# Performance work log

Hardware: AMD Instinct MI355X
Metric: run time of the kernel (lower is better)

The kernel has to match this reference:

```python
"""Bidirectional hybrid encoder block: parallel differential-attention and multi-head latent attention branches, each with a SiLU gate path, merged by input-dependent per-channel sigmoid gates and one output projection.

Inputs:
  x          (BATCH, SEQ, D_MODEL) float32 residual stream
  positions  (BATCH, SEQ) int32 token positions (used by ALiBi distances and the decoupled rotary key)
  per-layer parameters stacked along a leading DEPTH axis, plus the final RMSNorm gain.
Output:
  (BATCH, SEQ, D_MODEL)
"""
import math
import jax, jax.numpy as jnp
from jax import lax
import numpy as np

D_MODEL = 2048
BATCH = 4
SEQ = 4096
DEPTH = 1

A_HEADS = 8
A_HEAD_DIM = 64
A_V_DIM = 2 * A_HEAD_DIM
A_WIDTH = A_HEADS * A_V_DIM
B_HEADS = 8
B_Q_LORA = 512
B_KV_LORA = 512
B_NOPE = 128
B_ROPE = 64
B_V_DIM = 128
B_WIDTH = B_HEADS * B_V_DIM
N_BRANCH = 2

ROPE_THETA = 10000.0
NORM_EPS = 1e-6
SUBLN_EPS = 1e-5
Q_BLOCK = 128

A_Q_COLS = A_HEADS * 2 * A_HEAD_DIM
A_K_COLS = A_HEADS * 2 * A_HEAD_DIM
A_V_COLS = A_WIDTH
A_G_COLS = A_WIDTH
B_CQ_COLS = B_Q_LORA
B_CKV_COLS = B_KV_LORA
B_KR_COLS = B_ROPE
B_G_COLS = B_WIDTH
MERGE_COLS = N_BRANCH * D_MODEL
_SIZES = [A_Q_COLS, A_K_COLS, A_V_COLS, A_G_COLS, B_CQ_COLS, B_CKV_COLS, B_KR_COLS, B_G_COLS, MERGE_COLS]
IN_COLS = sum(_SIZES)
SPLIT_POINTS = [int(v) for v in np.cumsum(_SIZES)[:-1]]


def _rmsnorm(x, g, eps=NORM_EPS):
    xf = x.astype(jnp.float32)
    y = xf * lax.rsqrt(jnp.mean(xf * xf, axis=-1, keepdims=True) + eps)
    return y.astype(x.dtype) * g


def _lambda_init(layer_idx):
    return 0.8 - 0.6 * math.exp(-0.3 * layer_idx)


def _alibi_slopes(n_heads):
    return jnp.asarray([2.0 ** (-8.0 * (h + 1) / n_heads) for h in range(n_heads)], dtype=jnp.float32)


def _rope_cos_sin(pos):
    half = B_ROPE // 2
    inv = ROPE_THETA ** (-jnp.arange(half, dtype=jnp.float32) / half)
    ang = pos.astype(jnp.float32)[..., None] * inv
    return jnp.cos(ang), jnp.sin(ang)


def _apply_rope(t, cos, sin):
    half = t.shape[-1] // 2
    t1 = t[..., :half].astype(jnp.float32)
    t2 = t[..., half:].astype(jnp.float32)
    out = jnp.concatenate([t1 * cos - t2 * sin, t1 * sin + t2 * cos], axis=-1)
    return out.astype(t.dtype)


def _to_blocks(t):
    b, s = t.shape[0], t.shape[1]
    nb = s // Q_BLOCK
    return t.reshape(b, nb, Q_BLOCK, *t.shape[2:]).swapaxes(0, 1)


def _from_blocks(t):
    nb, b = t.shape[0], t.shape[1]
    return t.swapaxes(0, 1).reshape(b, nb * Q_BLOCK, *t.shape[3:])


def _diff_attention(q1, q2, k1, k2, v, pos_f, lam, slopes):
    scale = A_HEAD_DIM ** -0.5

    def one_block(args):
        qb1, qb2, pb = args
        dist = jnp.abs(pb[:, :, None] - pos_f[:, None, :])
        bias = -slopes[None, :, None, None] * dist[:, None]
        s1 = jnp.einsum('bqhd,bkhd->bhqk', qb1, k1).astype(jnp.float32) * scale + bias
        s2 = jnp.einsum('bqhd,bkhd->bhqk', qb2, k2).astype(jnp.float32) * scale + bias
        p = jax.nn.softmax(s1, axis=-1) - lam * jax.nn.softmax(s2, axis=-1)
        return jnp.einsum('bhqk,bkhe->bqhe', p.astype(v.dtype), v)

    out = lax.map(one_block, (_to_blocks(q1), _to_blocks(q2), _to_blocks(pos_f)))
    return _from_blocks(out)


def _mla_attention(q_nope, q_rope, k_nope, k_rope, v):
    scale = (B_NOPE + B_ROPE) ** -0.5

    def one_block(args):
        qn, qr = args
        s = (jnp.einsum('bqhd,bkhd->bhqk', qn, k_nope)
             + jnp.einsum('bqhr,bkr->bhqk', qr, k_rope)).astype(jnp.float32) * scale
        p = jax.nn.softmax(s, axis=-1)
        return jnp.einsum('bhqk,bkhe->bqhe', p.astype(v.dtype), v)

    out = lax.map(one_block, (_to_blocks(q_nope), _to_blocks(q_rope)))
    return _from_blocks(out)


def setup_inputs(seed: int = 0) -> dict:
    key = jax.random.key(seed)
    ks = jax.random.split(key, 20)
    f32 = jnp.float32
    nrm = lambda k, shape, fan_in: jax.random.normal(k, shape, f32) * (fan_in ** -0.5)
    gain = lambda k, shape: 1.0 + 0.02 * jax.random.normal(k, shape, f32)
    x = jax.random.normal(ks[0], (BATCH, SEQ, D_MODEL), f32)
    offsets = jax.random.randint(ks[1], (BATCH, 1), 0, 1024, dtype=jnp.int32)
    positions = (jnp.arange(SEQ, dtype=jnp.int32)[None, :] + offsets).astype(jnp.int32)
    return {
        "x": x,
        "positions": positions,
        "norm_g": gain(ks[2], (DEPTH, D_MODEL)),
        "w_in": nrm(ks[3], (DEPTH, D_MODEL, IN_COLS), D_MODEL),
        "lam_q1": 0.1 * jax.random.normal(ks[4], (DEPTH, A_HEAD_DIM), f32),
        "lam_k1": 0.1 * jax.random.normal(ks[5], (DEPTH, A_HEAD_DIM), f32),
        "lam_q2": 0.1 * jax.random.normal(ks[6], (DEPTH, A_HEAD_DIM), f32),
        "lam_k2": 0.1 * jax.random.normal(ks[7], (DEPTH, A_HEAD_DIM), f32),
        "a_subln_g": gain(ks[8], (DEPTH, A_V_DIM)),
        "w_oa": nrm(ks[9], (DEPTH, A_WIDTH, D_MODEL), A_WIDTH),
        "q_norm_g": gain(ks[10], (DEPTH, B_Q_LORA)),
        "w_uq": nrm(ks[11], (DEPTH, B_Q_LORA, B_HEADS * (B_NOPE + B_ROPE)), B_Q_LORA),
        "kv_norm_g": gain(ks[12], (DEPTH, B_KV_LORA)),
        "w_ukv": nrm(ks[13], (DEPTH, B_KV_LORA, B_HEADS * (B_NOPE + B_V_DIM)), B_KV_LORA),
        "w_ob": nrm(ks[14], (DEPTH, B_WIDTH, D_MODEL), B_WIDTH),
        "w_out": nrm(ks[15], (DEPTH, D_MODEL, D_MODEL), D_MODEL),
        "final_g": gain(ks[16], (D_MODEL,)),
    }


def reference(x, positions, norm_g, w_in, lam_q1, lam_k1, lam_q2, lam_k2, a_subln_g, w_oa,
              q_norm_g, w_uq, kv_norm_g, w_ukv, w_ob, w_out, final_g):
    b, s, _ = x.shape
    pos_f = positions.astype(jnp.float32)
    slopes = _alibi_slopes(A_HEADS)
    cos, sin = _rope_cos_sin(positions)
    for layer in range(DEPTH):
        lam_init = _lambda_init(layer)
        h = _rmsnorm(x, norm_g[layer])
        proj = h @ w_in[layer]
        aq, ak, av, ag, cq, ckv, kr, bg, mg = jnp.split(proj, SPLIT_POINTS, axis=-1)

        aq = aq.reshape(b, s, A_HEADS, 2, A_HEAD_DIM)
        ak = ak.reshape(b, s, A_HEADS, 2, A_HEAD_DIM)
        av = av.reshape(b, s, A_HEADS, A_V_DIM)
        lam = (jnp.exp(jnp.sum(lam_q1[layer].astype(jnp.float32) * lam_k1[layer].astype(jnp.float32)))
               - jnp.exp(jnp.sum(lam_q2[layer].astype(jnp.float32) * lam_k2[layer].astype(jnp.float32)))
               + lam_init)
        oa = _diff_attention(aq[..., 0, :], aq[..., 1, :], ak[..., 0, :], ak[..., 1, :], av,
                             pos_f, lam, slopes)
        oa = _rmsnorm(oa, a_subln_g[layer], SUBLN_EPS) * (1.0 - lam_init)
        ya = (oa.reshape(b, s, A_WIDTH) * jax.nn.silu(ag)) @ w_oa[layer]

        q = (_rmsnorm(cq, q_norm_g[layer]) @ w_uq[layer]).reshape(b, s, B_HEADS, B_NOPE + B_ROPE)
        kv = (_rmsnorm(ckv, kv_norm_g[layer]) @ w_ukv[layer]).reshape(b, s, B_HEADS, B_NOPE + B_V_DIM)
        q_nope, q_rope = q[..., :B_NOPE], q[..., B_NOPE:]
        k_nope, vb = kv[..., :B_NOPE], kv[..., B_NOPE:]
        q_rope = _apply_rope(q_rope, cos[:, :, None, :], sin[:, :, None, :])
        k_rope = _apply_rope(kr, cos, sin)
        ob = _mla_attention(q_nope, q_rope, k_nope, k_rope, vb)
        yb = (ob.reshape(b, s, B_WIDTH) * jax.nn.silu(bg)) @ w_ob[layer]

        ga, gb = jnp.split(mg, 2, axis=-1)
        merged = jax.nn.sigmoid(ga) * ya + jax.nn.sigmoid(gb) * yb
        x = x + merged @ w_out[layer]
    return _rmsnorm(x, final_g)
```

## Files before the change

kernel.hip:

```cpp
#include <hip/hip_runtime.h>
#include <cstdio>
#include <cstdint>

#define GAS __attribute__((address_space(1)))
#define LAS __attribute__((address_space(3)))
typedef unsigned short bf16;
typedef short bf16x8 __attribute__((ext_vector_type(8)));
typedef float f32x4 __attribute__((ext_vector_type(4)));
typedef float f32x2 __attribute__((ext_vector_type(2)));
typedef unsigned u32x4 __attribute__((ext_vector_type(4)));
typedef unsigned u32x2 __attribute__((ext_vector_type(2)));

#ifndef MK_N_LAUNCHES
#define MK_N_LAUNCHES 1
#endif
#ifndef NAIVE_P1
#define NAIVE_P1 0
#endif
#ifndef NAIVE_P2
#define NAIVE_P2 0
#endif
#ifndef NAIVE_P3
#define NAIVE_P3 0
#endif
#ifndef NAIVE_P4
#define NAIVE_P4 0
#endif
#ifndef NAIVE_P5
#define NAIVE_P5 0
#endif

constexpr int NB = 4, SEQ = 4096, T = NB * SEQ, DM = 2048;
constexpr int IN_COLS = 10304;
constexpr int OFF_AQ = 0, OFF_AK = 1024, OFF_AV = 2048, OFF_AG = 3072, OFF_CQ = 4096, OFF_CKV = 4608, OFF_KR = 5120, OFF_BG = 5184, OFF_MG = 6208;
constexpr int NP1 = 41 * 256;
constexpr int NQ = 1536, NKV = 2048;
constexpr int NWAVES = 8, NPHASE = 7;
constexpr float NORM_EPS = 1e-6f, SUBLN_EPS = 1e-5f, LAM_INIT = 0.2f;

constexpr size_t MiB = 1u << 20;
constexpr size_t WS_CTL = 0, CTL_ZERO_BYTES = 1 * MiB;
constexpr size_t WS_RSTDX = 1 * MiB;
constexpr size_t WS_SSQQ = WS_RSTDX + 256 * 1024;
constexpr size_t WS_SSQKV = WS_SSQQ + 512 * 1024;
constexpr size_t WS_ROWSS = 3 * MiB;
constexpr size_t WS_CS = 5 * MiB;
constexpr size_t WS_WUQ = 9 * MiB;
constexpr size_t WS_WUKV = 11 * MiB;
constexpr size_t WS_WOAB = 13 * MiB;
constexpr size_t WS_WOUT = 21 * MiB;
constexpr size_t WS_KR = 29 * MiB;
constexpr size_t WS_XB = 32 * MiB;
constexpr size_t WS_KV = WS_XB;
constexpr size_t WS_WIN = 96 * MiB;
constexpr size_t WS_Q = WS_WIN;
constexpr size_t WS_AQ = 144 * MiB, WS_AK = 176 * MiB, WS_AV = 208 * MiB;
constexpr size_t WS_MERGED = WS_AQ;
constexpr size_t WS_CQ = 240 * MiB, WS_CKV = 256 * MiB;
constexpr size_t WS_R = 272 * MiB, WS_SB = 336 * MiB;
constexpr size_t WS_STASH = 400 * MiB;
constexpr size_t WS_END = 432 * MiB;
constexpr size_t DO_ABIN = 0, DO_AGS = 64 * MiB, DO_BGS = 96 * MiB;

constexpr int CW_TMO = 0, CW_CODE = 1, CW_BAR = 4096;

constexpr int RING_BYTES = 131072;
constexpr int LDSCTL_OFF = 150 * 1024, MISC_OFF = LDSCTL_OFF + 320;
constexpr int LDS_BYTES = 154624;

#define RLX_AGENT __ATOMIC_RELAXED, __HIP_MEMORY_SCOPE_AGENT
#define LDS_WAIT() asm volatile("s_waitcnt lgkmcnt(0)" ::: "memory")
#define VM_WAIT() asm volatile("s_waitcnt vmcnt(0)" ::: "memory")
__device__ __forceinline__ unsigned f2bf(float f) { unsigned u = __builtin_bit_cast(unsigned, f); return (u + 0x7fffu + ((u >> 16) & 1u)) >> 16; }
__device__ __forceinline__ unsigned pk2(float lo, float hi) { return f2bf(lo) | (f2bf(hi) << 16); }
__device__ __forceinline__ float bf2f(unsigned short b) { return __builtin_bit_cast(float, (unsigned)b << 16); }
__device__ __forceinline__ float bflo(unsigned w) { return __builtin_bit_cast(float, w << 16); }
__device__ __forceinline__ float bfhi(unsigned w) { return __builtin_bit_cast(float, w & 0xffff0000u); }
__device__ __forceinline__ float silu_f(float v) { return v / (1.f + __expf(-v)); }
__device__ __forceinline__ float sigm_f(float v) { return 1.f / (1.f + __expf(-v)); }
__device__ __forceinline__ int lane_id() { int l; asm volatile("v_mbcnt_lo_u32_b32 %0, -1, 0\n\tv_mbcnt_hi_u32_b32 %0, -1, %0" : "=v"(l)); return l; }
__device__ __forceinline__ float wave_sum(float v) {
#pragma unroll
    for (int o = 1; o < 64; o <<= 1) v += __shfl_xor(v, o);
    return v;
}
__device__ __forceinline__ float wave_max(float v) {
#pragma unroll
    for (int o = 1; o < 64; o <<= 1) v = fmaxf(v, __shfl_xor(v, o));
    return v;
}

#define XB_TMO      128
#define XB_XCNT(j)  (256  + 64 * (j))
#define XB_XSUB(j)  (1280 + 64 * (j))
#define XB_XGEN(j)  (2304 + 64 * (j))
#define XB_TOP      3328
#define XB_TOPGEN   3392
#define XCD_BAR_WORDS 3456
#define XB_SPIN_CAP (1u << 18)
__device__ __forceinline__ unsigned xb_ld(unsigned* p)              { return __hip_atomic_load(p, __ATOMIC_RELAXED, __HIP_MEMORY_SCOPE_AGENT); }
__device__ __forceinline__ unsigned xb_add(unsigned* p, unsigned v) { return __hip_atomic_fetch_add(p, v, __ATOMIC_RELAXED, __HIP_MEMORY_SCOPE_AGENT); }
__device__ __forceinline__ unsigned xb_xcc_id() { return (unsigned)__builtin_amdgcn_s_getreg((3 << 11) | 20) & 0xFu; }
#define XB_SPIN(cond, bar) do { unsigned _sp = 0; while (cond) { __builtin_amdgcn_s_sleep(1); \
    if ((++_sp & 255u) == 0u) { if (xb_ld(&(bar)[XB_TMO])) break; if (_sp > XB_SPIN_CAP) { atomicAdd(&(bar)[XB_TMO], 1u); break; } } } } while (0)
struct XcdBarrier { unsigned* bar; unsigned x; volatile LAS unsigned* st; };
__device__ __forceinline__ XcdBarrier xcd_barrier_post(unsigned* bar, volatile LAS unsigned* st) {
    XcdBarrier b; b.bar = bar; b.x = xb_xcc_id(); b.st = st;
    if (threadIdx.x == 0) (void)xb_add(&bar[XB_XCNT(b.x)], 1u);
    return b;
}
__device__ __forceinline__ void xcd_barrier_complete(unsigned* bar, unsigned x, unsigned& nloc, unsigned& nx) {
    const unsigned G = gridDim.x * gridDim.y * gridDim.z;
    unsigned sum, cnt, mine, sp = 0u;
// ... 34 lines not shown
        }
    }
    __syncthreads();
}

struct Args { const void* in[17]; float* out; unsigned char* ws; int ph_lo, ph_hi, li, pad; };
struct Frame {
    LAS unsigned char* lds;
    volatile LAS unsigned* MISC;
    int wave, vcu, G;
    const void* const* in; float* out; unsigned char* ws;
};
#define IN_X(F)      ((const float*)(F).in[0])
#define IN_POS(F)    ((const int*)(F).in[1])
#define IN_NORMG(F)  ((const float*)(F).in[2])
#define IN_WIN(F)    ((const float*)(F).in[3])
#define IN_LQ1(F)    ((const float*)(F).in[4])
#define IN_LK1(F)    ((const float*)(F).in[5])
#define IN_LQ2(F)    ((const float*)(F).in[6])
#define IN_LK2(F)    ((const float*)(F).in[7])
#define IN_SUBLNG(F) ((const float*)(F).in[8])
#define IN_WOA(F)    ((const float*)(F).in[9])
#define IN_QNG(F)    ((const float*)(F).in[10])
#define IN_WUQ(F)    ((const float*)(F).in[11])
#define IN_KVNG(F)   ((const float*)(F).in[12])
#define IN_WUKV(F)   ((const float*)(F).in[13])
#define IN_WOB(F)    ((const float*)(F).in[14])
#define IN_WOUT(F)   ((const float*)(F).in[15])
#define IN_FINALG(F) ((const float*)(F).in[16])
#define W_CTL(F)    ((unsigned*)((F).ws + WS_CTL))
#define W_RSTDX(F)  ((float*)((F).ws + WS_RSTDX))
#define W_SSQQ(F)   ((float*)((F).ws + WS_SSQQ))
#define W_SSQKV(F)  ((float*)((F).ws + WS_SSQKV))
#define W_ROWSS(F)  ((float*)((F).ws + WS_ROWSS))
#define W_CS(F)     ((f32x2*)((F).ws + WS_CS))
#define W_WIN(F)    ((bf16*)((F).ws + WS_WIN))
#define W_WUQ(F)    ((bf16*)((F).ws + WS_WUQ))
#define W_WUKV(F)   ((bf16*)((F).ws + WS_WUKV))
#define W_WOAB(F)   ((bf16*)((F).ws + WS_WOAB))
#define W_WOUT(F)   ((bf16*)((F).ws + WS_WOUT))
#define W_KR(F)     ((bf16*)((F).ws + WS_KR))
#define W_XB(F)     ((bf16*)((F).ws + WS_XB))
#define W_KV(F)     ((bf16*)((F).ws + WS_KV))
#define W_Q(F)      ((bf16*)((F).ws + WS_Q))
#define W_AQ(F)     ((bf16*)((F).ws + WS_AQ))
#define W_AK(F)     ((bf16*)((F).ws + WS_AK))
#define W_AV(F)     ((bf16*)((F).ws + WS_AV))
#define W_MERGED(F) ((bf16*)((F).ws + WS_MERGED))
#define W_CQ(F)     ((bf16*)((F).ws + WS_CQ))
#define W_CKV(F)    ((bf16*)((F).ws + WS_CKV))
#define W_R(F)      ((bf16*)((F).ws + WS_R))
#define W_SB(F)     ((bf16*)((F).ws + WS_SB))
#define W_STASH(F)  ((float*)((F).ws + WS_STASH))
#define W_ABIN(F)   ((bf16*)((unsigned char*)(F).out + DO_ABIN))
#define W_AGS(F)    ((bf16*)((unsigned char*)(F).out + DO_AGS))
#define W_BGS(F)    ((bf16*)((unsigned char*)(F).out + DO_BGS))

__device__ __forceinline__ int win_src_col(int n) {
    const int t = n >> 8, c = n & 255;
    if (t < 20) return n;
    if (t < 24) return OFF_BG + (n - 5120);
    if (t < 40) { const int j = t - 24; return c < 128 ? OFF_MG + 128 * j + c : OFF_MG + 2048 + 128 * j + (c - 128); }
    if (c < 32) return OFF_KR + c;
    if (c >= 128 && c < 160) return OFF_KR + 32 + (c - 128);
    return -1;
}
__device__ __forceinline__ int wuq_src_col(int n) {
    const int t = n >> 8, c = n & 255;
    if (t < 4) return (2 * t + (c >> 7)) * 192 + (c & 127);
    const int u = t - 4, cc = c & 127, hh = 4 * u + (cc >> 5);
    return hh * 192 + 128 + (c >> 7) * 32 + (cc & 31);
}
__device__ __forceinline__ void p0_transpose_item(const float* W, int ldw, int src0, const float* gain, int k0, bf16* WT, int nrow0, int ldt, int kdst0, LAS float* scr, int lane) {
    if (src0 >= 0) {
#pragma unroll 8
        for (int i = 0; i < 32; ++i) { const int kk = 2 * i + (lane >> 5); float v = W[(size_t)(k0 + kk) * ldw + src0 + (lane & 31)]; if (gain) v *= gain[k0 + kk]; scr[kk * 33 + (lane & 31)] = v; }
    } else {
#pragma unroll 8
        for (int i = 0; i < 32; ++i) { const int kk = 2 * i + (lane >> 5); scr[kk * 33 + (lane & 31)] = 0.f; }
    }
    LDS_WAIT(); asm volatile("" ::: "memory");
    const int c = lane & 7;
#pragma unroll
    for (int j = 0; j < 4; ++j) { const int n = (lane >> 3) + 8 * j; const LAS float* s = scr + (8 * c) * 33 + n;
        u32x4 o; o.x = pk2(s[0 * 33], s[1 * 33]); o.y = pk2(s[2 * 33], s[3 * 33]); o.z = pk2(s[4 * 33], s[5 * 33]); o.w = pk2(s[6 * 33], s[7 * 33]);
        *(u32x4*)(WT + (size_t)(nrow0 + n) * ldt + kdst0 + k0 + 8 * c) = o; }
    LDS_WAIT(); asm volatile("" ::: "memory");
}
__device__ __forceinline__ void p0_prologue(Frame& F) {
    LAS float* scr = (LAS float*)(F.lds + F.wave * 16384);
    const int gw = F.vcu * NWAVES + F.wave, NGW = F.G * NWAVES, lane = lane_id();
    constexpr int I_IN = (DM / 64) * (NP1 / 32), I_UQ = (512 / 64) * (NQ / 32), I_UKV = (512 / 64) * (NKV / 32), I_OA = (1024 / 64) * (DM / 32), I_OUT = (DM / 64) * (DM / 32);
    constexpr int NITEMS = I_IN + I_UQ + I_UKV + 2 * I_OA + I_OUT;
    for (int it = gw; it < NITEMS; it += NGW) {
        int r = it;
        if (r < I_IN) { const int nb = r % (NP1 / 32), kb = r / (NP1 / 32); p0_transpose_item(IN_WIN(F), IN_COLS, win_src_col(nb * 32), IN_NORMG(F), kb * 64, W_WIN(F), nb * 32, DM, 0, scr, lane); continue; } r -= I_IN;
        if (r < I_UQ) { const int nb = r % (NQ / 32), kb = r / (NQ / 32); p0_transpose_item(IN_WUQ(F), NQ, wuq_src_col(nb * 32), IN_QNG(F), kb * 64, W_WUQ(F), nb * 32, 512, 0, scr, lane); continue; } r -= I_UQ;
        if (r < I_UKV) { const int nb = r % (NKV / 32), kb = r / (NKV / 32); p0_transpose_item(IN_WUKV(F), NKV, nb * 32, IN_KVNG(F), kb * 64, W_WUKV(F), nb * 32, 512, 0, scr, lane); continue; } r -= I_UKV;
        if (r < I_OA) { const int nb = r % (DM / 32), kb = r / (DM / 32); p0_transpose_item(IN_WOA(F), DM, nb * 32, nullptr, kb * 64, W_WOAB(F), nb * 32, 2048, 0, scr, lane); continue; } r -= I_OA;
        if (r < I_OA) { const int nb = r % (DM / 32), kb = r / (DM / 32); p0_transpose_item(IN_WOB(F), DM, nb * 32, nullptr, kb * 64, W_WOAB(F), nb * 32, 2048, 1024, scr, lane); continue; } r -= I_OA;
        { const int nb = r % (DM / 32), kb = r / (DM / 32); p0_transpose_item(IN_WOUT(F), DM, nb * 32, nullptr, kb * 64, W_WOUT(F), nb * 32, 2048, 0, scr, lane); }
    }
    for (int m = gw; m < T; m += NGW) {
        const f32x4* xr = (const f32x4*)(IN_X(F) + (size_t)m * DM) + lane;
        f32x4 v[8]; float s = 0.f;
#pragma unroll
        for (int j = 0; j < 8; ++j) { v[j] = xr[64 * j]; s += (v[j].x * v[j].x + v[j].y * v[j].y) + (v[j].z * v[j].z + v[j].w * v[j].w); }
        s = wave_sum(s);
        if (lane == 0) W_RSTDX(F)[m] = 1.0f / sqrtf(s * (1.f / DM) + NORM_EPS);
        u32x2* o8 = (u32x2*)(W_XB(F) + (size_t)m * DM) + lane;
#pragma unroll
        for (int j = 0; j < 8; ++j) { u32x2 w; w.x = pk2(v[j].x, v[j].y); w.y = pk2(v[j].z, v[j].w); o8[64 * j] = w; }
    }
    for (int e = (F.vcu * NWAVES * 64 + F.wave * 64 + lane); e < T * 32; e += F.G * NWAVES * 64) {
        const int row = e >> 5, i = e & 31;
        const float inv = exp2f(-(float)i * (13.287712379549449f / 32.f));
        const float ang = (float)IN_POS(F)[row] * inv;
        const double a = (double)ang, n = __builtin_rint(a * 0.15915494309189535), rr = __builtin_fma(-n, 6.283185307179586, a);
        const float rf = (float)rr;
        W_CS(F)[e] = (f32x2){cosf(rf), sinf(rf)};
    }
}

template <class Epi> __device__ __forceinline__ void naive_gemm(const bf16* A, int lda, const bf16* Bt, int ldb, int M, int N, int K, const Epi& epi, int gw, int NGW, int lane, int kmid) {
    const int nN = N / 256, nU = (M / 16) * nN, fr = lane & 15, fq = lane >> 4;
    for (int u = gw; u < nU; u += NGW) {
        const int pn = u % nN, row0 = (u / nN) * 16;
        f32x4 acc[16];
#pragma unroll
        for (int t = 0; t < 16; ++t) acc[t] = (f32x4){0.f, 0.f, 0.f, 0.f};
        const bf16* ap = A + (size_t)(row0 + fr) * lda + 8 * fq; const bf16* bp = Bt + (size_t)(256 * pn + fr) * ldb + 8 * fq;
        for (int k0 = 0; k0 < K; k0 += 32) {
// ... 275 lines not shown
}
}

struct SrcPlain { const char* A; const char* B; size_t tstep;
    __device__ __forceinline__ const char* a(const pg8::Unit& u) const { return A + (size_t)u.pm * tstep; }
    __device__ __forceinline__ const char* b(const pg8::Unit& u) const { return B + (size_t)u.pn * tstep; } };
struct SrcP2 { const char *A0, *A1, *B0, *B1; size_t tstep;
    __device__ __forceinline__ const char* a(const pg8::Unit& u) const { return (u.pn < 6 ? A0 : A1) + (size_t)u.pm * tstep; }
    __device__ __forceinline__ const char* b(const pg8::Unit& u) const { return u.pn < 6 ? B0 + (size_t)u.pn * tstep : B1 + (size_t)(u.pn - 6) * tstep; } };

__device__ __forceinline__ float fq_sum(float v) { v += __shfl_xor(v, 16); v += __shfl_xor(v, 32); return v; }
struct EpiP1 {
    static constexpr bool PERM = true; static __device__ __forceinline__ bool keep(const pg8::Unit&) { return false; }
    Frame F;
    __device__ __forceinline__ void operator()(f32x4 (&acc)[2][2][4][2], const pg8::Unit& u, int wr, int wc, int fr, int fq) const {
        const int pn = u.pn, row0 = u.pm * 256 + wr * 64 + fr, c8 = 32 * wc + 8 * fq;
        const float* rstd = W_RSTDX(F);
        if (pn < 16 || (pn >= 20 && pn < 24)) {
            bf16* dst; int cb; bool act = false;
            if (pn < 4) { dst = W_AQ(F); cb = pn * 256; } else if (pn < 8) { dst = W_AK(F); cb = (pn - 4) * 256; } else if (pn < 12) { dst = W_AV(F); cb = (pn - 8) * 256; }
            else if (pn < 16) { dst = W_AGS(F); cb = (pn - 12) * 256; act = true; } else { dst = W_BGS(F); cb = (pn - 20) * 256; act = true; }
#pragma unroll
            for (int ai = 0; ai < 2; ++ai)
#pragma unroll
                for (int m = 0; m < 4; ++m) { const int row = row0 + ai * 128 + m * 16; const float rs = rstd[row]; bf16* rowp = dst + (size_t)row * 1024 + cb + c8;
#pragma unroll
                    for (int bj = 0; bj < 2; ++bj) { f32x4 v0 = acc[ai][bj][m][0] * rs, v1 = acc[ai][bj][m][1] * rs;
                        if (act) {
#pragma unroll
                            for (int e = 0; e < 4; ++e) { v0[e] = silu_f(v0[e]); v1[e] = silu_f(v1[e]); } }
                        *(u32x4*)(rowp + bj * 128) = pg8::pack8(v0, v1); } }
        } else if (pn < 20) {
            bf16* dst = pn < 18 ? W_CQ(F) : W_CKV(F); float* ssq = pn < 18 ? W_SSQQ(F) : W_SSQKV(F); const int cb = (pn & 1) * 256;
#pragma unroll
            for (int ai = 0; ai < 2; ++ai)
#pragma unroll
                for (int m = 0; m < 4; ++m) { const int row = row0 + ai * 128 + m * 16; const float rs = rstd[row]; bf16* rowp = dst + (size_t)row * 512 + cb + c8; float s = 0.f;
#pragma unroll
                    for (int bj = 0; bj < 2; ++bj) { const f32x4 v0 = acc[ai][bj][m][0] * rs, v1 = acc[ai][bj][m][1] * rs;
                        s += (v0[0] * v0[0] + v0[1] * v0[1]) + (v0[2] * v0[2] + v0[3] * v0[3]) + (v1[0] * v1[0] + v1[1] * v1[1]) + (v1[2] * v1[2] + v1[3] * v1[3]);
                        *(u32x4*)(rowp + bj * 128) = pg8::pack8(v0, v1); }
                    s = fq_sum(s);
                    if (fq == 0) ssq[(size_t)row * 8 + (pn & 1) * 4 + wc] = s; }
        } else if (pn < 40) {
            bf16* Rp = W_R(F); bf16* Sp = W_SB(F); const int cb = (pn - 24) * 128 + c8;
#pragma unroll
            for (int ai = 0; ai < 2; ++ai)
#pragma unroll
                for (int m = 0; m < 4; ++m) { const int row = row0 + ai * 128 + m * 16; const float rs = rstd[row]; f32x4 r0, r1, s0, s1;
#pragma unroll
                    for (int e = 0; e < 4; ++e) { const float sa0 = sigm_f(acc[ai][0][m][0][e] * rs), sb0 = sigm_f(acc[ai][1][m][0][e] * rs), sa1 = sigm_f(acc[ai][0][m][1][e] * rs), sb1 = sigm_f(acc[ai][1][m][1][e] * rs);
                        r0[e] = sa0 / sb0; s0[e] = sb0; r1[e] = sa1 / sb1; s1[e] = sb1; }
                    *(u32x4*)(Rp + (size_t)row * 2048 + cb) = pg8::pack8(r0, r1); *(u32x4*)(Sp + (size_t)row * 2048 + cb) = pg8::pack8(s0, s1); }
        } else if (wc == 0) {
            bf16* kr = W_KR(F); const f32x2* cs = W_CS(F);
#pragma unroll
            for (int ai = 0; ai < 2; ++ai)
#pragma unroll
                for (int m = 0; m < 4; ++m) { const int row = row0 + ai * 128 + m * 16; const float rs = rstd[row]; const f32x4* cp = (const f32x4*)(cs + (size_t)row * 32 + 8 * fq); f32x4 a0, a1, b0, b1;
#pragma unroll
                    for (int n = 0; n < 2; ++n) { const f32x4 x1 = acc[ai][0][m][n] * rs, x2 = acc[ai][1][m][n] * rs; const f32x4 c01 = cp[2 * n], c23 = cp[2 * n + 1];
                        f32x4 o1, o2;
                        o1[0] = x1[0] * c01[0] - x2[0] * c01[1]; o2[0] = x1[0] * c01[1] + x2[0] * c01[0]; o1[1] = x1[1] * c01[2] - x2[1] * c01[3]; o2[1] = x1[1] * c01[3] + x2[1] * c01[2];
                        o1[2] = x1[2] * c23[0] - x2[2] * c23[1]; o2[2] = x1[2] * c23[1] + x2[2] * c23[0]; o1[3] = x1[3] * c23[2] - x2[3] * c23[3]; o2[3] = x1[3] * c23[3] + x2[3] * c23[2];
                        if (n == 0) { a0 = o1; b0 = o2; } else { a1 = o1; b1 = o2; } }
                    *(u32x4*)(kr + (size_t)row * 64 + 8 * fq) = pg8::pack8(a0, a1); *(u32x4*)(kr + (size_t)row * 64 + 32 + 8 * fq) = pg8::pack8(b0, b1); }
        }
    }
};
struct EpiP2 {
    static constexpr bool PERM = true; static __device__ __forceinline__ bool keep(const pg8::Unit&) { return false; }
    Frame F;
    __device__ __forceinline__ void operator()(f32x4 (&acc)[2][2][4][2], const pg8::Unit& u, int wr, int wc, int fr, int fq) const {
        const int pn = u.pn, row0 = u.pm * 256 + wr * 64 + fr, c8 = 32 * wc + 8 * fq;
        if (pn < 4) {
            bf16* q = W_Q(F); const float* ssq = W_SSQQ(F);
#pragma unroll
            for (int ai = 0; ai < 2; ++ai)
#pragma unroll
                for (int m = 0; m < 4; ++m) { const int row = row0 + ai * 128 + m * 16; const float rs = rstd8(ssq + (size_t)row * 8, 1.f / 512.f, NORM_EPS);
#pragma unroll
                    for (int bj = 0; bj < 2; ++bj) *(u32x4*)(q + (size_t)row * NQ + (2 * pn + bj) * 192 + c8) = pg8::pack8(acc[ai][bj][m][0] * rs, acc[ai][bj][m][1] * rs); }
        } else if (pn < 6) {
            bf16* q = W_Q(F); const float* ssq = W_SSQQ(F); const f32x2* cs = W_CS(F); const int head = 4 * (pn - 4) + wc;
#pragma unroll
            for (int ai = 0; ai < 2; ++ai)
#pragma unroll
                for (int m = 0; m < 4; ++m) { const int row = row0 + ai * 128 + m * 16; const float rs = rstd8(ssq + (size_t)row * 8, 1.f / 512.f, NORM_EPS); const f32x4* cp = (const f32x4*)(cs + (size_t)row * 32 + 8 * fq); f32x4 a0, a1, b0, b1;
#pragma unroll
                    for (int n = 0; n < 2; ++n) { const f32x4 x1 = acc[ai][0][m][n] * rs, x2 = acc[ai][1][m][n] * rs; const f32x4 c01 = cp[2 * n], c23 = cp[2 * n + 1];
                        f32x4 o1, o2;
                        o1[0] = x1[0] * c01[0] - x2[0] * c01[1]; o2[0] = x1[0] * c01[1] + x2[0] * c01[0]; o1[1] = x1[1] * c01[2] - x2[1] * c01[3]; o2[1] = x1[1] * c01[3] + x2[1] * c01[2];
                        o1[2] = x1[2] * c23[0] - x2[2] * c23[1]; o2[2] = x1[2] * c23[1] + x2[2] * c23[0]; o1[3] = x1[3] * c23[2] - x2[3] * c23[3]; o2[3] = x1[3] * c23[3] + x2[3] * c23[2];
                        if (n == 0) { a0 = o1; b0 = o2; } else { a1 = o1; b1 = o2; } }
                    *(u32x4*)(q + (size_t)row * NQ + head * 192 + 128 + 8 * fq) = pg8::pack8(a0, a1); *(u32x4*)(q + (size_t)row * NQ + head * 192 + 160 + 8 * fq) = pg8::pack8(b0, b1); }
        } else {
            bf16* kv = W_KV(F); const float* ssq = W_SSQKV(F);
#pragma unroll
            for (int ai = 0; ai < 2; ++ai)
#pragma unroll
                for (int m = 0; m < 4; ++m) { const int row = row0 + ai * 128 + m * 16; const float rs = rstd8(ssq + (size_t)row * 8, 1.f / 512.f, NORM_EPS);
#pragma unroll
                    for (int bj = 0; bj < 2; ++bj) *(u32x4*)(kv + (size_t)row * NKV + (pn - 6) * 256 + bj * 128 + c8) = pg8::pack8(acc[ai][bj][m][0] * rs, acc[ai][bj][m][1] * rs); }
        }
    }
};
struct EpiP4 {
    static constexpr bool PERM = true; static __device__ __forceinline__ bool keep(const pg8::Unit& u) { return u.part == 0; }
    Frame F;
    __device__ __forceinline__ void operator()(f32x4 (&acc)[2][2][4][2], const pg8::Unit& u, int wr, int wc, int fr, int fq) const {
        const size_t o0 = (size_t)(u.pm * 256 + wr * 64 + fr) * 2048 + u.pn * 256 + 32 * wc + 8 * fq;
        if (u.part == 0) {
            const bf16* Rp = W_R(F);
#pragma unroll
            for (int ai = 0; ai < 2; ++ai)
#pragma unroll
                for (int m = 0; m < 4; ++m) {
#pragma unroll
                    for (int bj = 0; bj < 2; ++bj) { const u32x4 w = *(const u32x4*)(Rp + o0 + (size_t)(ai * 128 + m * 16) * 2048 + bj * 128); f32x4 r0, r1; pg8::unpack8(w, r0, r1); acc[ai][bj][m][0] *= r0; acc[ai][bj][m][1] *= r1; }
                    if (m & 1) asm volatile("" ::: "memory"); }
        } else {
            const bf16* Sp = W_SB(F); bf16* Mp = W_MERGED(F);
// ... 163 lines not shown
  (void)NLD;
  SLOAD(SE, 0); asm volatile("s_waitcnt vmcnt(0)" ::: "memory"); SWRITE(0, SE); __syncthreads();
  qkt<MODE>(pA0, pA1, K_lds, qr, ql, r32, hi); partialSM<MODE>(pA0, pA1, m_reg, mnA, alA, qpos, nslope, kpl);
  SLOAD(SO, 64); if constexpr (SDEPTH == 2) { SLOAD(SE, 2 * 64); }
  SWAIT(); SWRITE(1, SO); __syncthreads();
#pragma unroll 1
  for (int j = 1; j + 1 < NT; j += 2) {
    SBAR(); qkt<MODE>(pB0, pB1, K_lds + KBUF, qr, ql, r32, hi);
    finishSM(pA0, pA1, alA, l_reg, pa0, pa1, pa2, pa3); SBAR();
    SLOAD(SO, (j + SDEPTH) * 64); SBAR();
    pv_d0(o, vb0, pa0, pa1, pa2, pa3); partialSM<MODE>(pB0, pB1, m_reg, mnB, alB, qpos, nslope, kpl + j * 64);
    __syncthreads(); SWAIT(); SWRITE(0, SE);
    RESC(alB); __syncthreads();
    SBAR(); qkt<MODE>(pA0, pA1, K_lds, qr, ql, r32, hi);
    finishSM(pB0, pB1, alB, l_reg, pa0, pa1, pa2, pa3); SBAR();
    if (SDEPTH == 1 || j + 3 < NT) SLOAD(SE, (j + 1 + SDEPTH) * 64); SBAR();
    pv_d0(o, vb0 + SHM_V, pa0, pa1, pa2, pa3); partialSM<MODE>(pA0, pA1, m_reg, mnA, alA, qpos, nslope, kpl + (j + 1) * 64);
    __syncthreads(); SWAIT(); SWRITE(1, SO);
    RESC(alA); __syncthreads();
  }
  SBAR(); qkt<MODE>(pB0, pB1, K_lds + KBUF, qr, ql, r32, hi);
  finishSM(pA0, pA1, alA, l_reg, pa0, pa1, pa2, pa3); SBAR();
  pv_d0(o, vb0, pa0, pa1, pa2, pa3); partialSM<MODE>(pB0, pB1, m_reg, mnB, alB, qpos, nslope, kpl + (NT - 1) * 64);
  __syncthreads(); RESC(alB);
  finishSM(pB0, pB1, alB, l_reg, pa0, pa1, pa2, pa3); SBAR();
  pv_d0(o, vb0 + SHM_V, pa0, pa1, pa2, pa3);
  if (hi == 0) li_l[r32] = l_reg; asm volatile("s_waitcnt lgkmcnt(0)" ::: "memory");
#pragma unroll
  for (int r = 0; r < 16; ++r) { const float rl = __builtin_amdgcn_rcpf(li_l[crow(r, hi)]);
#pragma unroll
    for (int d0 = 0; d0 < 4; ++d0) o[d0][r] *= rl; }
#undef SLOAD
#undef SWRITE
#undef SWAIT
#undef RESC
}
#undef SBAR
}

#ifndef ATT_SDEPTH0
#define ATT_SDEPTH0 2
#endif
#ifndef ATT_SDEPTH1
#define ATT_SDEPTH1 1
#endif
__device__ __forceinline__ void p3_fast(Frame& F) {
    using att::f32x16; using att::crow;
    LAS unsigned char* lds = F.lds;
    const int wid = F.wave;
    const float lam = lambda_full(F);
#ifndef ATT_SKIP_A
    const int nUA = (512 - F.vcu + F.G - 1) / F.G;
#pragma unroll 1
    for (int v = 0; v < 2 * nUA; ++v) {
        const int u = F.vcu + (v >> 1) * F.G, map = v & 1;
        const int bh = u >> 4, qb = u & 15, b = bh >> 3, h = bh & 7; const size_t tok0 = (size_t)b * SEQ; const int q0 = qb * 256;
        const int lane = lane_id(), tid = wid * 64 + lane, r32 = lane & 31, hi = lane >> 5;
        __syncthreads();
        if (map == 0) { LAS float* kp = (LAS float*)(lds + att::OFF_KPOS); const int* ps = IN_POS(F) + tok0; for (int i = tid; i < SEQ; i += NWAVES * 64) kp[i] = (float)ps[i]; }
        const int qrow = q0 + wid * 32 + r32; const float qpos = (float)IN_POS(F)[tok0 + qrow]; const float nslope = -exp2f(-(float)(h + 1)) * 8.0f;
        const bf16* Qw = W_AQ(F) + (tok0 + qrow) * 1024 + h * 128 + map * 64 + hi * 8;
        const bf16* Kh = W_AK(F) + tok0 * 1024 + h * 128 + map * 64; const bf16* Vh = W_AV(F) + tok0 * 1024 + h * 128;
        f32x16 o[4];
        att::attn_core<0, ATT_SDEPTH0>(o, Qw, Kh, nullptr, Vh, qpos, nslope, lds);
        float* stash = W_STASH(F) + ((size_t)blockIdx.x * 512 + tid) * 64;
        if (map == 0) {
#pragma unroll
            for (int d0 = 0; d0 < 4; ++d0)
#pragma unroll
                for (int g = 0; g < 4; ++g) *(f32x4*)(stash + d0 * 16 + 4 * g) = (f32x4){o[d0][4 * g], o[d0][4 * g + 1], o[d0][4 * g + 2], o[d0][4 * g + 3]};
        } else {
            int rb = q0 + wid * 32 + 4 * hi; asm volatile("" : "+v"(rb));
#pragma unroll
            for (int d0 = 0; d0 < 4; ++d0)
#pragma unroll
                for (int g = 0; g < 4; ++g) { const f32x4 t = *(const f32x4*)(stash + d0 * 16 + 4 * g);
#pragma unroll
                    for (int e = 0; e < 4; ++e) o[d0][4 * g + e] = t[e] - lam * o[d0][4 * g + e]; }
            float ss[16];
#pragma unroll
            for (int r = 0; r < 16; ++r) { float s = 0.f;
#pragma unroll
                for (int d0 = 0; d0 < 4; ++d0) s += o[d0][r] * o[d0][r];
                s += __shfl_xor(s, 1); s += __shfl_xor(s, 2); s += __shfl_xor(s, 4); s += __shfl_xor(s, 8); s += __shfl_xor(s, 16); ss[r] = s; }
            const float* sg = IN_SUBLNG(F); const bf16* ags = W_AGS(F); bf16* abin = W_ABIN(F);
            float gcol[4];
#pragma unroll
            for (int d0 = 0; d0 < 4; ++d0) gcol[d0] = sg[d0 * 32 + r32] * (1.f - LAM_INIT);
#pragma unroll
            for (int r = 0; r < 16; ++r) { const float rs = 1.0f / sqrtf(ss[r] * (1.f / 128.f) + SUBLN_EPS); const size_t row = tok0 + rb + (r & 3) + 8 * (r >> 2);
#pragma unroll
                for (int d0 = 0; d0 < 4; ++d0) { const int col = h * 128 + d0 * 32 + r32; abin[row * 2048 + col] = (bf16)f2bf(o[d0][r] * rs * gcol[d0] * bf2f(ags[row * 1024 + col])); } }
        }
    }
#endif
#ifndef ATT_SKIP_B
#pragma unroll 1
    for (int u = F.vcu; u < 512; u += F.G) {
        const int bh = u >> 4, qb = u & 15, b = bh >> 3, h = bh & 7; const size_t tok0 = (size_t)b * SEQ; const int q0 = qb * 256;
        const int lane = lane_id(), r32 = lane & 31, hi = lane >> 5;
        __syncthreads();
        const int qrow = q0 + wid * 32 + r32;
        const bf16* Qw = W_Q(F) + (tok0 + qrow) * NQ + h * 192 + hi * 8;
        const bf16* Kh = W_KV(F) + tok0 * NKV + h * 256; const bf16* Kr = W_KR(F) + tok0 * 64;
        f32x16 o[4];
        att::attn_core<1, ATT_SDEPTH1>(o, Qw, Kh, Kr, Kh + 128, 0.f, 0.f, lds);
        const bf16* bgs = W_BGS(F); bf16* abin = W_ABIN(F);
        int rb = q0 + wid * 32 + 4 * hi; asm volatile("" : "+v"(rb));
#pragma unroll
        for (int r = 0; r < 16; ++r) { const size_t row = tok0 + rb + (r & 3) + 8 * (r >> 2);
#pragma unroll
            for (int d0 = 0; d0 < 4; ++d0) { const int col = h * 128 + d0 * 32 + r32; abin[row * 2048 + 1024 + col] = (bf16)f2bf(o[d0][r] * bf2f(bgs[row * 1024 + col])); } }
    }
#endif
}

__device__ __forceinline__ void p6_final(Frame& F) {
    const int gw = F.vcu * NWAVES + F.wave, NGW = F.G * NWAVES, lane = lane_id();
    for (int m = gw; m < T; m += NGW) {
        float s = lane < 32 ? W_ROWSS(F)[(size_t)m * 32 + lane] : 0.f;
        s = wave_sum(s);
        const float rs = 1.0f / sqrtf(s * (1.f / DM) + NORM_EPS);
        f32x4* yr = (f32x4*)(F.out + (size_t)m * DM) + lane; const f32x4* gr = (const f32x4*)IN_FINALG(F) + lane;
#pragma unroll
        for (int j = 0; j < 8; ++j) { const f32x4 y = yr[64 * j], g = gr[64 * j]; yr[64 * j] = (f32x4){y.x * rs * g.x, y.y * rs * g.y, y.z * rs * g.z, y.w * rs * g.w}; }
    }
}

__global__ void __launch_bounds__(NWAVES * 64, 2) mk_fwd(Args args) {
    extern __shared__ __attribute__((aligned(16))) unsigned char lds[];
    Frame F;
    F.lds = (LAS unsigned char*)lds;
    F.MISC = (volatile LAS unsigned*)(F.lds + MISC_OFF);
    F.wave = __builtin_amdgcn_readfirstlane((int)threadIdx.x >> 6);
    F.G = gridDim.x; { const int bx = blockIdx.x; F.vcu = (F.G % 8 == 0) ? (bx % 8) * (F.G / 8) + bx / 8 : bx; }
    F.in = args.in; F.out = args.out; F.ws = args.ws;
    for (int u = threadIdx.x; u < (LDS_BYTES - LDSCTL_OFF) / 4; u += NWAVES * 64) ((LAS unsigned*)(F.lds + LDSCTL_OFF))[u] = 0u;
    __syncthreads();
    XcdBarrier bar; bar.bar = W_CTL(F) + CW_BAR + args.li * XCD_BAR_WORDS; bar.x = 0; bar.st = nullptr;
    if (MK_N_LAUNCHES != NPHASE) bar = xcd_barrier_post(W_CTL(F) + CW_BAR + args.li * XCD_BAR_WORDS, F.MISC + 8);
#define GRID_BAR() do { if (MK_N_LAUNCHES != NPHASE) xcd_barrier(bar); } while (0)
    const int lo = args.ph_lo, hi = args.ph_hi;
#define IN(k) (lo <= (k) && (k) < hi)
#define BOTH(k) (IN(k) && IN((k) + 1))
    const int gw = F.vcu * NWAVES + F.wave, NGW = F.G * NWAVES;

    if (IN(0)) { p0_prologue(F); if (BOTH(0)) GRID_BAR(); }
    if (IN(1)) {
#if NAIVE_P1
        NEpiP1 e{F}; naive_gemm(W_XB(F), DM, W_WIN(F), DM, T, NP1, DM, e, gw, NGW, lane_id(), 0);
#else
        pg8::StaticOrder S; S.init(T, NP1, F.G, (int)blockIdx.x); SrcPlain P{(const char*)W_XB(F), (const char*)W_WIN(F), (size_t)256 * DM * 2}; EpiP1 E{F};
        pg8::gemm_phase(F.lds, DM, DM / 64, S, P, E);
#endif
        if (BOTH(1)) GRID_BAR();
    }
    if (IN(2)) {
#if NAIVE_P2
        NEpiQ eq{F}; naive_gemm(W_CQ(F), 512, W_WUQ(F), 512, T, NQ, 512, eq, gw, NGW, lane_id(), 0);
        NEpiKV ek{F}; naive_gemm(W_CKV(F), 512, W_WUKV(F), 512, T, NKV, 512, ek, gw, NGW, lane_id(), 0);
#else
        pg8::StaticOrder S; S.init(T, NQ + NKV, F.G, (int)blockIdx.x); SrcP2 P{(const char*)W_CQ(F), (const char*)W_CKV(F), (const char*)W_WUQ(F), (const char*)W_WUKV(F), (size_t)256 * 512 * 2}; EpiP2 E{F};
        pg8::gemm_phase(F.lds, 512, 8, S, P, E);
#endif
        if (BOTH(2)) GRID_BAR();
    }
    if (IN(3)) {
#if NAIVE_P3
        p3_naive(F);
#else
        p3_fast(F);
#endif
        if (BOTH(3)) GRID_BAR();
    }
    if (IN(4)) {
#if NAIVE_P4
        NEpiMerge e{F}; naive_gemm(W_ABIN(F), 2048, W_WOAB(F), 2048, T, DM, 2048, e, gw, NGW, lane_id(), 1024);
#else
        OrderP4 S; S.S.init(T, DM, F.G, (int)blockIdx.x); SrcP4 P{(const char*)W_ABIN(F), (const char*)W_WOAB(F), (size_t)256 * 2048 * 2}; EpiP4 E{F};
        pg8::gemm_phase(F.lds, 2048, 16, S, P, E);
#endif
        if (BOTH(4)) GRID_BAR();
    }
    if (IN(5)) {
#if NAIVE_P5
        NEpiOut e{F}; naive_gemm(W_MERGED(F), 2048, W_WOUT(F), 2048, T, DM, 2048, e, gw, NGW, lane_id(), 0);
#else
        pg8::StaticOrder S; S.init(T, DM, F.G, (int)blockIdx.x); SrcPlain P{(const char*)W_MERGED(F), (const char*)W_WOUT(F), (size_t)256 * 2048 * 2}; EpiP5 E{F};
        pg8::gemm_phase(F.lds, 2048, 32, S, P, E);
#endif
        if (BOTH(5)) GRID_BAR();
    }
    if (IN(6)) p6_final(F);
#undef IN
#undef BOTH
}

extern "C" void kernel_launch(void* const* d_in, const int* in_sizes, int n_in, void* d_out, int out_size, void* d_ws, size_t ws_size, hipStream_t stream) {
    static int grid = 0;
    if (grid == 0) {
        if (n_in != 17 || in_sizes[0] != T * DM || out_size != T * DM || ws_size < WS_END) { fprintf(stderr, "kernel_launch: unexpected shapes (n_in %d, in0 %d, out %d, ws %zu)\n", n_in, n_in > 0 ? in_sizes[0] : -1, out_size, ws_size); grid = -1; return; }
        int dev = 0, cus = 0, per_cu = 0;
        if (hipGetDevice(&dev) != hipSuccess || hipDeviceGetAttribute(&cus, hipDeviceAttributeMultiprocessorCount, dev) != hipSuccess) { grid = -1; return; }
        if (hipFuncSetAttribute((const void*)mk_fwd, hipFuncAttributeMaxDynamicSharedMemorySize, LDS_BYTES) != hipSuccess) { fprintf(stderr, "kernel_launch: hipFuncSetAttribute failed\n"); grid = -1; return; }
        if (hipOccupancyMaxActiveBlocksPerMultiprocessor(&per_cu, (const void*)mk_fwd, NWAVES * 64, LDS_BYTES) != hipSuccess || per_cu < 1) { fprintf(stderr, "kernel_launch: occupancy query reports %d blocks per CU\n", per_cu); }
        (void)hipGetLastError();
        grid = cus;
    }
    if (grid < 0) return;
    if (hipMemsetAsync((char*)d_ws + WS_CTL, 0, CTL_ZERO_BYTES, stream) != hipSuccess) { fprintf(stderr, "kernel_launch: memset failed\n"); return; }
    Args a{};
    for (int i = 0; i < 17; ++i) a.in[i] = d_in[i];
    a.out = (float*)d_out; a.ws = (unsigned char*)d_ws;
    for (int li = 0; li < MK_N_LAUNCHES; ++li) {
        if (MK_N_LAUNCHES == NPHASE) { a.ph_lo = li; a.ph_hi = li + 1; } else { a.ph_lo = li * NPHASE / MK_N_LAUNCHES; a.ph_hi = (li + 1) * NPHASE / MK_N_LAUNCHES; }
        a.li = li;
        hipLaunchKernelGGL(mk_fwd, dim3(grid), dim3(NWAVES * 64), LDS_BYTES, stream, a);
        const hipError_t le = hipPeekAtLastError();
        if (le != hipSuccess) { fprintf(stderr, "kernel_launch: launch %d failed: %s\n", li, hipGetErrorName(le)); break; }
    }
}
```

Baseline: 2.158 ms.

## Split-K the rotary-key column tile of the input projection and vectorise weight transposes

The last 256-column tile of the fused input GEMM, which only carries the 64 rotary-key columns, is removed from the main GEMM schedule. It is instead computed as a four-way split-K pass into a float32 partial buffer, and a new element-wise pass at the start of phase 2 sums the partials and applies rstd and RoPE. The goal is to stop that mostly-empty tile from leaving a straggler at the end of the phase. The prologue weight transpose now uses 128-bit vector loads instead of scalar loads. Repetition macros for profiling are also added, all defaulting to one, and the fp32 partial round-trip adds some extra memory traffic.

```diff
diff --git a/kernel.hip b/kernel.hip
--- a/kernel.hip
+++ b/kernel.hip
@@ -13,6 +13,30 @@
 
 #ifndef MK_N_LAUNCHES
 #define MK_N_LAUNCHES 1
+#endif
+#ifndef REP_P0
+#define REP_P0 1
+#endif
+#ifndef REP_P1
+#define REP_P1 1
+#endif
+#ifndef REP_P2
+#define REP_P2 1
+#endif
+#ifndef REP_P3A
+#define REP_P3A 1
+#endif
+#ifndef REP_P3B
+#define REP_P3B 1
+#endif
+#ifndef REP_P4
+#define REP_P4 1
+#endif
+#ifndef REP_P5
+#define REP_P5 1
+#endif
+#ifndef REP_P6
+#define REP_P6 1
 #endif
 #ifndef NAIVE_P1
 #define NAIVE_P1 0
@@ -59,6 +83,7 @@
 constexpr size_t WS_CQ = 240 * MiB, WS_CKV = 256 * MiB;
 constexpr size_t WS_R = 272 * MiB, WS_SB = 336 * MiB;
 constexpr size_t WS_STASH = 400 * MiB;
+constexpr size_t WS_KRP = WS_STASH;
 constexpr size_t WS_END = 432 * MiB;
 constexpr size_t DO_ABIN = 0, DO_AGS = 64 * MiB, DO_BGS = 96 * MiB;
 
@@ -199,6 +224,7 @@
 #define W_R(F)      ((bf16*)((F).ws + WS_R))
 #define W_SB(F)     ((bf16*)((F).ws + WS_SB))
 #define W_STASH(F)  ((float*)((F).ws + WS_STASH))
+#define W_KRP(F)    ((float*)((F).ws + WS_KRP))
 #define W_ABIN(F)   ((bf16*)((unsigned char*)(F).out + DO_ABIN))
 #define W_AGS(F)    ((bf16*)((unsigned char*)(F).out + DO_AGS))
 #define W_BGS(F)    ((bf16*)((unsigned char*)(F).out + DO_BGS))
@@ -219,12 +245,16 @@
     return hh * 192 + 128 + (c >> 7) * 32 + (cc & 31);
 }
 __device__ __forceinline__ void p0_transpose_item(const float* W, int ldw, int src0, const float* gain, int k0, bf16* WT, int nrow0, int ldt, int kdst0, LAS float* scr, int lane) {
+    const int kq = lane >> 3, n4 = (lane & 7) * 4;
     if (src0 >= 0) {
-#pragma unroll 8
-        for (int i = 0; i < 32; ++i) { const int kk = 2 * i + (lane >> 5); float v = W[(size_t)(k0 + kk) * ldw + src0 + (lane & 31)]; if (gain) v *= gain[k0 + kk]; scr[kk * 33 + (lane & 31)] = v; }
+        f32x4 v[8];
+#pragma unroll
+        for (int i = 0; i < 8; ++i) v[i] = *(const f32x4*)(W + (size_t)(k0 + kq + 8 * i) * ldw + src0 + n4);
+#pragma unroll
+        for (int i = 0; i < 8; ++i) { const int kk = kq + 8 * i; const float g = gain ? gain[k0 + kk] : 1.f; LAS float* d = scr + kk * 33 + n4; d[0] = v[i].x * g; d[1] = v[i].y * g; d[2] = v[i].z * g; d[3] = v[i].w * g; }
     } else {
-#pragma unroll 8
-        for (int i = 0; i < 32; ++i) { const int kk = 2 * i + (lane >> 5); scr[kk * 33 + (lane & 31)] = 0.f; }
+#pragma unroll
+        for (int i = 0; i < 8; ++i) { LAS float* d = scr + (kq + 8 * i) * 33 + n4; d[0] = 0.f; d[1] = 0.f; d[2] = 0.f; d[3] = 0.f; }
     }
     LDS_WAIT(); asm volatile("" ::: "memory");
     const int c = lane & 7;
@@ -606,22 +636,40 @@
                     for (int e = 0; e < 4; ++e) { const float sa0 = sigm_f(acc[ai][0][m][0][e] * rs), sb0 = sigm_f(acc[ai][1][m][0][e] * rs), sa1 = sigm_f(acc[ai][0][m][1][e] * rs), sb1 = sigm_f(acc[ai][1][m][1][e] * rs);
                         r0[e] = sa0 / sb0; s0[e] = sb0; r1[e] = sa1 / sb1; s1[e] = sb1; }
                     *(u32x4*)(Rp + (size_t)row * 2048 + cb) = pg8::pack8(r0, r1); *(u32x4*)(Sp + (size_t)row * 2048 + cb) = pg8::pack8(s0, s1); }
-        } else if (wc == 0) {
-            bf16* kr = W_KR(F); const f32x2* cs = W_CS(F);
-#pragma unroll
-            for (int ai = 0; ai < 2; ++ai)
-#pragma unroll
-                for (int m = 0; m < 4; ++m) { const int row = row0 + ai * 128 + m * 16; const float rs = rstd[row]; const f32x4* cp = (const f32x4*)(cs + (size_t)row * 32 + 8 * fq); f32x4 a0, a1, b0, b1;
-#pragma unroll
-                    for (int n = 0; n < 2; ++n) { const f32x4 x1 = acc[ai][0][m][n] * rs, x2 = acc[ai][1][m][n] * rs; const f32x4 c01 = cp[2 * n], c23 = cp[2 * n + 1];
-                        f32x4 o1, o2;
-                        o1[0] = x1[0] * c01[0] - x2[0] * c01[1]; o2[0] = x1[0] * c01[1] + x2[0] * c01[0]; o1[1] = x1[1] * c01[2] - x2[1] * c01[3]; o2[1] = x1[1] * c01[3] + x2[1] * c01[2];
-                        o1[2] = x1[2] * c23[0] - x2[2] * c23[1]; o2[2] = x1[2] * c23[1] + x2[2] * c23[0]; o1[3] = x1[3] * c23[2] - x2[3] * c23[3]; o2[3] = x1[3] * c23[3] + x2[3] * c23[2];
-                        if (n == 0) { a0 = o1; b0 = o2; } else { a1 = o1; b1 = o2; } }
-                    *(u32x4*)(kr + (size_t)row * 64 + 8 * fq) = pg8::pack8(a0, a1); *(u32x4*)(kr + (size_t)row * 64 + 32 + 8 * fq) = pg8::pack8(b0, b1); }
         }
     }
 };
+struct EpiKR {
+    static constexpr bool PERM = true; static __device__ __forceinline__ bool keep(const pg8::Unit&) { return false; }
+    Frame F;
+    __device__ __forceinline__ void operator()(f32x4 (&acc)[2][2][4][2], const pg8::Unit& u, int wr, int wc, int fr, int fq) const {
+        if (wc != 0) return;
+        float* krp = W_KRP(F) + ((size_t)u.part * T + u.pm * 256 + wr * 64 + fr) * 64 + 8 * fq;
+#pragma unroll
+        for (int ai = 0; ai < 2; ++ai)
+#pragma unroll
+            for (int m = 0; m < 4; ++m)
+#pragma unroll
+                for (int bj = 0; bj < 2; ++bj)
+#pragma unroll
+                    for (int n = 0; n < 2; ++n) *(f32x4*)(krp + (size_t)(ai * 128 + m * 16) * 64 + bj * 32 + 4 * n) = acc[ai][bj][m][n];
+    }
+};
+struct OrderKR { int G, c;
+    __device__ bool next(int i, pg8::Unit& u) const { const int L = i * G + c; if (L >= 256) return false; u.pm = L >> 2; u.pn = 40; u.part = L & 3; return true; } };
+struct SrcKR { const char* A; const char* B; size_t tstep;
+    __device__ __forceinline__ const char* a(const pg8::Unit& u) const { return A + (size_t)u.pm * tstep + (size_t)u.part * 1024; }
+    __device__ __forceinline__ const char* b(const pg8::Unit& u) const { return B + (size_t)40 * tstep + (size_t)u.part * 1024; } };
+__device__ __forceinline__ void kr_finish(Frame& F) {
+    const float* krp = W_KRP(F); const float* rstd = W_RSTDX(F); const f32x2* cs = W_CS(F); bf16* kr = W_KR(F);
+    for (int e = (F.vcu * NWAVES + F.wave) * 64 + lane_id(); e < T * 32; e += F.G * NWAVES * 64) {
+        const int row = e >> 5, i = e & 31; float x1 = 0.f, x2 = 0.f;
+#pragma unroll
+        for (int sl = 0; sl < 4; ++sl) { x1 += krp[((size_t)sl * T + row) * 64 + i]; x2 += krp[((size_t)sl * T + row) * 64 + 32 + i]; }
+        const float rs = rstd[row]; x1 *= rs; x2 *= rs; const f32x2 c = cs[e];
+        kr[(size_t)row * 64 + i] = (bf16)f2bf(x1 * c.x - x2 * c.y); kr[(size_t)row * 64 + 32 + i] = (bf16)f2bf(x1 * c.y + x2 * c.x);
+    }
+}
 struct EpiP2 {
     static constexpr bool PERM = true; static __device__ __forceinline__ bool keep(const pg8::Unit&) { return false; }
     Frame F;
@@ -891,8 +939,8 @@
 #ifndef ATT_SKIP_A
     const int nUA = (512 - F.vcu + F.G - 1) / F.G;
 #pragma unroll 1
-    for (int v = 0; v < 2 * nUA; ++v) {
-        const int u = F.vcu + (v >> 1) * F.G, map = v & 1;
+    for (int v = 0; v < 2 * nUA * REP_P3A; ++v) {
+        const int u = F.vcu + ((v >> 1) % nUA) * F.G, map = v & 1;
         const int bh = u >> 4, qb = u & 15, b = bh >> 3, h = bh & 7; const size_t tok0 = (size_t)b * SEQ; const int q0 = qb * 256;
         const int lane = lane_id(), tid = wid * 64 + lane, r32 = lane & 31, hi = lane >> 5;
         __syncthreads();
@@ -934,6 +982,8 @@
     }
 #endif
 #ifndef ATT_SKIP_B
+#pragma unroll 1
+    for (int rep = 0; rep < REP_P3B; ++rep)
 #pragma unroll 1
     for (int u = F.vcu; u < 512; u += F.G) {
         const int bh = u >> 4, qb = u & 15, b = bh >> 3, h = bh & 7; const size_t tok0 = (size_t)b * SEQ; const int q0 = qb * 256;
@@ -984,13 +1034,14 @@
 #define BOTH(k) (IN(k) && IN((k) + 1))
     const int gw = F.vcu * NWAVES + F.wave, NGW = F.G * NWAVES;
 
-    if (IN(0)) { p0_prologue(F); if (BOTH(0)) GRID_BAR(); }
+    if (IN(0)) { for (int rep = 0; rep < REP_P0; ++rep) p0_prologue(F); if (BOTH(0)) GRID_BAR(); }
     if (IN(1)) {
 #if NAIVE_P1
         NEpiP1 e{F}; naive_gemm(W_XB(F), DM, W_WIN(F), DM, T, NP1, DM, e, gw, NGW, lane_id(), 0);
 #else
-        pg8::StaticOrder S; S.init(T, NP1, F.G, (int)blockIdx.x); SrcPlain P{(const char*)W_XB(F), (const char*)W_WIN(F), (size_t)256 * DM * 2}; EpiP1 E{F};
-        pg8::gemm_phase(F.lds, DM, DM / 64, S, P, E);
+        pg8::StaticOrder S; S.init(T, 40 * 256, F.G, (int)blockIdx.x); SrcPlain P{(const char*)W_XB(F), (const char*)W_WIN(F), (size_t)256 * DM * 2}; EpiP1 E{F};
+        for (int rep = 0; rep < REP_P1; ++rep) pg8::gemm_phase(F.lds, DM, DM / 64, S, P, E);
+        { OrderKR S2{F.G, F.vcu}; SrcKR P2{(const char*)W_XB(F), (const char*)W_WIN(F), (size_t)256 * DM * 2}; EpiKR E2{F}; pg8::gemm_phase(F.lds, DM, 8, S2, P2, E2); }
 #endif
         if (BOTH(1)) GRID_BAR();
     }
@@ -999,8 +1050,9 @@
         NEpiQ eq{F}; naive_gemm(W_CQ(F), 512, W_WUQ(F), 512, T, NQ, 512, eq, gw, NGW, lane_id(), 0);
         NEpiKV ek{F}; naive_gemm(W_CKV(F), 512, W_WUKV(F), 512, T, NKV, 512, ek, gw, NGW, lane_id(), 0);
 #else
+        kr_finish(F);
         pg8::StaticOrder S; S.init(T, NQ + NKV, F.G, (int)blockIdx.x); SrcP2 P{(const char*)W_CQ(F), (const char*)W_CKV(F), (const char*)W_WUQ(F), (const char*)W_WUKV(F), (size_t)256 * 512 * 2}; EpiP2 E{F};
-        pg8::gemm_phase(F.lds, 512, 8, S, P, E);
+        for (int rep = 0; rep < REP_P2; ++rep) pg8::gemm_phase(F.lds, 512, 8, S, P, E);
 #endif
         if (BOTH(2)) GRID_BAR();
     }
@@ -1017,7 +1069,7 @@
         NEpiMerge e{F}; naive_gemm(W_ABIN(F), 2048, W_WOAB(F), 2048, T, DM, 2048, e, gw, NGW, lane_id(), 1024);
 #else
         OrderP4 S; S.S.init(T, DM, F.G, (int)blockIdx.x); SrcP4 P{(const char*)W_ABIN(F), (const char*)W_WOAB(F), (size_t)256 * 2048 * 2}; EpiP4 E{F};
-        pg8::gemm_phase(F.lds, 2048, 16, S, P, E);
+        for (int rep = 0; rep < REP_P4; ++rep) pg8::gemm_phase(F.lds, 2048, 16, S, P, E);
 #endif
         if (BOTH(4)) GRID_BAR();
     }
@@ -1026,7 +1078,7 @@
         NEpiOut e{F}; naive_gemm(W_MERGED(F), 2048, W_WOUT(F), 2048, T, DM, 2048, e, gw, NGW, lane_id(), 0);
 #else
         pg8::StaticOrder S; S.init(T, DM, F.G, (int)blockIdx.x); SrcPlain P{(const char*)W_MERGED(F), (const char*)W_WOUT(F), (size_t)256 * 2048 * 2}; EpiP5 E{F};
-        pg8::gemm_phase(F.lds, 2048, 32, S, P, E);
+        for (int rep = 0; rep < REP_P5; ++rep) pg8::gemm_phase(F.lds, 2048, 32, S, P, E);
 #endif
         if (BOTH(5)) GRID_BAR();
     }
```

After: 2.064 ms. 4.3% less time.
